# Kernel optimization log

Hardware: AMD Instinct MI355X
Metric: run time of the kernel (lower is better)

Reference implementation:

```python
"""Hybrid diffusion / flow-matching backbone: DEPTH layers of a parallel-head-group trunk over latent tokens with an un-noised context prefix.

Each layer: RMSNorm + adaLN modulation -> ONE combined input projection whose columns feed two head groups that read the same normalised input:
  (A) bidirectional HGRN2 gated linear recurrence with state expansion (4 heads, 128x128 state per head), chunkwise form, one scan per direction
      with its own forget-gate projection and learned per-layer lower bound; each latent scan starts from that direction's final context state;
  (B) chunked gMLP spatial gating unit (4 heads of 128 channels, a dense 128x128 position-mixing matrix per head, chunks of 128 positions).
Group outputs are concatenated into ONE output projection, gated residual add. Then RMSNorm + adaLN -> gated MLP with a depthwise 3x3 convolution over the latent grid
(centre row, width 3, on the context sequence) between up-projection and GELU, gated residual add. Final RMSNorm on the latent stream.

Inputs:  x (BATCH, SEQ, D_MODEL), c (BATCH, D_MODEL), ctx (BATCH, CTX_LEN, D_MODEL), c_ctx (D_MODEL,), per-layer stacked parameters.
Output:  latent stream (BATCH, SEQ, D_MODEL).
"""
import jax, jax.numpy as jnp
from jax import lax

D_MODEL = 1024
BATCH = 8
SEQ = 4096
DEPTH = 2

GRID_W = 64
CTX_LEN = 256
HG_DIM = 128
HG_WIDTH = D_MODEL // 2
HG_HEADS = HG_WIDTH // HG_DIM
MLP_WIDTH = D_MODEL - HG_WIDTH
MLP_HEADS = 4
MLP_DIM = MLP_WIDTH // MLP_HEADS
MLP_CHUNK = 128
SCAN_CHUNK = 32
MIX_WIDTH = HG_WIDTH + MLP_WIDTH
PROJ_WIDTH = 5 * HG_WIDTH + 2 * MLP_WIDTH
D_FF = 2816
CONV_W = 3
EPS = 1e-6


def rmsnorm(x, gain):
    xf = x.astype(jnp.float32)
    y = xf * lax.rsqrt(jnp.mean(xf * xf, axis=-1, keepdims=True) + EPS)
    return (y * gain.astype(jnp.float32)).astype(x.dtype)


def layernorm(x, gain, bias):
    xf = x.astype(jnp.float32)
    mu = jnp.mean(xf, axis=-1, keepdims=True)
    var = jnp.mean(jnp.square(xf - mu), axis=-1, keepdims=True)
    y = (xf - mu) * lax.rsqrt(var + EPS) * gain.astype(jnp.float32) + bias.astype(jnp.float32)
    return y.astype(x.dtype)


def modulate(h, shift, scale):
    return h * (1.0 + scale) + shift


def split_heads(a, n_heads):
    b, t, w = a.shape
    return a.reshape(b, t, n_heads, w // n_heads).transpose(0, 2, 1, 3)


def merge_heads(a):
    b, h, t, d = a.shape
    return a.transpose(0, 2, 1, 3).reshape(b, t, h * d)


def flip_t(a):
    return jnp.flip(a, axis=2)


def lower_bounds(logits):
    cum = jnp.cumsum(jax.nn.softmax(logits.astype(jnp.float32), axis=0), axis=0)
    return cum - cum[0:1]


def forget_gate(f_logit, lb, first):
    f = f_logit.astype(jnp.float32)
    if first:
        return jax.nn.log_sigmoid(f), jax.nn.sigmoid(-f)
    gate = lb + (1.0 - lb) * jax.nn.sigmoid(f)
    return jnp.log(gate), 1.0 - gate


def hgrn2_gates(p, lb_f, lb_b, first):
    w = HG_WIDTH
    logf_f, k_f = forget_gate(p[..., :w], lb_f, first)
    logf_b, k_b = forget_gate(p[..., w:2 * w], lb_b, first)
    v = p[..., 2 * w:3 * w].astype(jnp.float32)
    return tuple(split_heads(a, HG_HEADS) for a in (logf_f, k_f, logf_b, k_b, v))


def advance_state(h, k, v, b):
    b_last = b[:, :, -1:, :]
    return (jnp.exp(b_last)[:, :, 0, :, None] * h
            + jnp.einsum('bhsk,bhsv->bhkv', k * jnp.exp(b_last - b), v))


def chunk_gla(q, k, v, log_f, h0):
    """Chunkwise gated linear recurrence S_t = diag(f_t) S_{t-1} + k_t v_t^T, o_t = S_t^T q_t.
    q, k, log_f: (B,H,T,K); v: (B,H,T,V); h0: (B,H,K,V). Returns o (B,H,T,V), final state."""
    b_, h_, t, _ = q.shape
    n = t // SCAN_CHUNK

    def to_chunks(a):
        return jnp.moveaxis(a.reshape(b_, h_, n, SCAN_CHUNK, a.shape[-1]), 2, 0)

    mask = jnp.tril(jnp.ones((SCAN_CHUNK, SCAN_CHUNK), dtype=bool))[:, :, None]

    def step(h, blk):
        qc, kc, vc, gc = blk
        b = jnp.cumsum(gc, axis=2)
        o_inter = jnp.einsum('bhtk,bhkv->bhtv', qc * jnp.exp(b), h)
        diff = b[:, :, :, None, :] - b[:, :, None, :, :]
        decay = jnp.where(mask, jnp.exp(jnp.where(mask, diff, 0.0)), 0.0)
        scores = jnp.einsum('bhtk,bhsk,bhtsk->bhts', qc, kc, decay)
        o = o_inter + jnp.einsum('bhts,bhsv->bhtv', scores, vc)
        return advance_state(h, kc, vc, b), o

    h_end, o = lax.scan(step, h0, (to_chunks(q), to_chunks(k), to_chunks(v), to_chunks(log_f)))
    o = jnp.moveaxis(o, 0, 2).reshape(b_, h_, t, v.shape[-1])
    return o, h_end


def chunk_sgu(u, v, ln_g, ln_b, w_s, b_s):
    """gMLP spatial gating over chunks of MLP_CHUNK positions: gelu(u) * (W_s LN(gelu(v)) + b), bidirectional (dense W_s)."""
    bsz, t, _ = u.shape
    n = t // MLP_CHUNK
    u = jax.nn.gelu(u, approximate=False).reshape(bsz, n, MLP_CHUNK, MLP_HEADS, MLP_DIM)
    v = jax.nn.gelu(v, approximate=False).reshape(bsz, n, MLP_CHUNK, MLP_HEADS, MLP_DIM)
    v = layernorm(v, ln_g.reshape(MLP_HEADS, MLP_DIM), ln_b.reshape(MLP_HEADS, MLP_DIM))
    z = jnp.einsum('hpq,bnqhc->bnphc', w_s.astype(v.dtype), v) + jnp.transpose(b_s)[None, None, :, :, None]
    return (u * z).reshape(bsz, t, MLP_WIDTH)


def token_mixers(p, lb_f, lb_b, first, h0_f, h0_b, hg_gain, sgu_g, sgu_b, w_s, b_s):
    """Both head groups on one sequence. p: (B,T,PROJ_WIDTH). Returns (B,T,MIX_WIDTH), final fwd/bwd states."""
    w = HG_WIDTH
    logf_f, k_f, logf_b, k_b, v = hgrn2_gates(p, lb_f, lb_b, first)
    q = split_heads(jax.nn.silu(p[..., 3 * w:4 * w].astype(jnp.float32)), HG_HEADS) * (HG_DIM ** -0.5)
    o_f, h_f = chunk_gla(q, k_f, v, logf_f, h0_f)
    o_b, h_b = chunk_gla(flip_t(q), flip_t(k_b), flip_t(v), flip_t(logf_b), h0_b)
    o = rmsnorm(o_f + flip_t(o_b), hg_gain.reshape(HG_HEADS, 1, HG_DIM))
    o_hg = merge_heads(o).astype(p.dtype) * jax.nn.silu(p[..., 4 * w:5 * w])
    o_mlp = chunk_sgu(p[..., 5 * w:5 * w + MLP_WIDTH], p[..., 5 * w + MLP_WIDTH:], sgu_g, sgu_b, w_s, b_s)
    return jnp.concatenate([o_hg, o_mlp], axis=-1), h_f, h_b


def conv_ffn(h, w_up, taps, conv_b, w_down, rows):
    """Gated MLP with depthwise conv on the activation branch. rows=None: plain sequence (centre row of taps, width 3)."""
    a, g = jnp.split(h @ w_up, 2, axis=-1)
    bsz, t, f = g.shape
    if rows is None:
        g2, tp = g.reshape(bsz, 1, t, f), taps[1:2]
    else:
        g2, tp = g.reshape(bsz, rows, GRID_W, f), taps
    gc = lax.conv_general_dilated(g2, tp[:, :, None, :].astype(g.dtype), (1, 1), 'SAME',
                                  dimension_numbers=('NHWC', 'HWIO', 'NHWC'), feature_group_count=f)
    gc = gc.reshape(bsz, t, f) + conv_b
    return (a * jax.nn.gelu(gc, approximate=False)) @ w_down


def setup_inputs(seed: int = 0) -> dict:
    key = jax.random.key(seed)
    ks = jax.random.split(key, 22)
    nrm = jax.random.normal
    L, D, F = DEPTH, D_MODEL, D_FF
    return {
        "x": nrm(ks[0], (BATCH, SEQ, D), jnp.float32),
        "c": nrm(ks[1], (BATCH, D), jnp.float32),
        "ctx": nrm(ks[2], (BATCH, CTX_LEN, D), jnp.float32),
        "c_ctx": nrm(ks[3], (D,), jnp.float32),
        "w_ada": nrm(ks[4], (L, D, 6 * D), jnp.float32) * (0.5 * D ** -0.5),
        "b_ada": nrm(ks[5], (L, 6 * D), jnp.float32) * 0.02,
        "norm_mix": 1.0 + 0.1 * nrm(ks[6], (L, D), jnp.float32),
        "norm_ffn": 1.0 + 0.1 * nrm(ks[7], (L, D), jnp.float32),
        "w_in": nrm(ks[8], (L, D, PROJ_WIDTH), jnp.float32) * D ** -0.5,
        "lb_logits_fwd": nrm(ks[9], (L, HG_WIDTH), jnp.float32),
        "lb_logits_bwd": nrm(ks[10], (L, HG_WIDTH), jnp.float32),
        "hg_norm": 1.0 + 0.1 * nrm(ks[11], (L, HG_WIDTH), jnp.float32),
        "sgu_norm_g": 1.0 + 0.1 * nrm(ks[12], (L, MLP_WIDTH), jnp.float32),
        "sgu_norm_b": 0.02 * nrm(ks[13], (L, MLP_WIDTH), jnp.float32),
        "w_spatial": nrm(ks[14], (L, MLP_HEADS, MLP_CHUNK, MLP_CHUNK), jnp.float32) * MLP_CHUNK ** -0.5,
        "b_spatial": 1.0 + 0.1 * nrm(ks[15], (L, MLP_HEADS, MLP_CHUNK), jnp.float32),
        "w_out": nrm(ks[16], (L, MIX_WIDTH, D), jnp.float32) * MIX_WIDTH ** -0.5,
        "w_up": nrm(ks[17], (L, D, 2 * F), jnp.float32) * D ** -0.5,
        "conv_w": nrm(ks[18], (L, CONV_W, CONV_W, F), jnp.float32) / CONV_W,
        "conv_b": 0.02 * nrm(ks[19], (L, F), jnp.float32),
        "w_down": nrm(ks[20], (L, F, D), jnp.float32) * F ** -0.5,
        "norm_final": 1.0 + 0.1 * nrm(ks[21], (D,), jnp.float32),
    }


def reference(x, c, ctx, c_ctx, w_ada, b_ada, norm_mix, norm_ffn, w_in, lb_logits_fwd, lb_logits_bwd,
              hg_norm, sgu_norm_g, sgu_norm_b, w_spatial, b_spatial, w_out, w_up, conv_w, conv_b, w_down,
              norm_final):
    w = HG_WIDTH
    rows = x.shape[1] // GRID_W
    bsz = x.shape[0]
    lb_f_all = lower_bounds(lb_logits_fwd)
    lb_b_all = lower_bounds(lb_logits_bwd)
    ada = jnp.einsum('bd,lde->lbe', jax.nn.silu(c), w_ada) + b_ada[:, None, :]
    ada_c = jnp.einsum('d,lde->le', jax.nn.silu(c_ctx), w_ada) + b_ada
    h0 = jnp.zeros((bsz, HG_HEADS, HG_DIM, HG_DIM), jnp.float32)
    xc = ctx
    for l in range(DEPTH):
        first, last = l == 0, l == DEPTH - 1
        sh1, sc1, g1, sh2, sc2, g2 = (m[:, None, :] for m in jnp.split(ada[l], 6, axis=-1))
        csh1, csc1, cg1, csh2, csc2, cg2 = jnp.split(ada_c[l], 6, axis=-1)
        lb_f, lb_b = lb_f_all[l], lb_b_all[l]
        mix_args = (hg_norm[l], sgu_norm_g[l], sgu_norm_b[l], w_spatial[l], b_spatial[l])

        hc = modulate(rmsnorm(xc, norm_mix[l]), csh1, csc1)
        if last:
            logf_f, k_f, logf_b, k_b, vc = hgrn2_gates(hc @ w_in[l][:, :3 * w], lb_f, lb_b, first)
            hf_c = advance_state(h0, k_f, vc, jnp.cumsum(logf_f, axis=2))
            hb_c = advance_state(h0, flip_t(k_b), flip_t(vc), jnp.cumsum(flip_t(logf_b), axis=2))
        else:
            oc, hf_c, hb_c = token_mixers(hc @ w_in[l], lb_f, lb_b, first, h0, h0, *mix_args)

        h = modulate(rmsnorm(x, norm_mix[l]), sh1, sc1)
        o, _, _ = token_mixers(h @ w_in[l], lb_f, lb_b, first, hf_c, hb_c, *mix_args)
        x = x + g1 * (o @ w_out[l])
        h2 = modulate(rmsnorm(x, norm_ffn[l]), sh2, sc2)
        x = x + g2 * conv_ffn(h2, w_up[l], conv_w[l], conv_b[l], w_down[l], rows)

        if not last:
            xc = xc + cg1 * (oc @ w_out[l])
            hc2 = modulate(rmsnorm(xc, norm_ffn[l]), csh2, csc2)
            xc = xc + cg2 * conv_ffn(hc2, w_up[l], conv_w[l], conv_b[l], w_down[l], None)
    return rmsnorm(x, norm_final)
```

## Files before the change

### kernel.hip

```cpp
#include <hip/hip_runtime.h>
#include <hip/hip_cooperative_groups.h>
#include <cstdio>
namespace cg = cooperative_groups;

#define LAS __attribute__((address_space(3)))
typedef unsigned short bf16_t;
typedef short bf16x8 __attribute__((ext_vector_type(8)));
typedef float f32x4 __attribute__((ext_vector_type(4)));
typedef float f32x2 __attribute__((ext_vector_type(2)));
typedef unsigned u32x4 __attribute__((ext_vector_type(4)));
typedef unsigned u32x2 __attribute__((ext_vector_type(2)));
typedef __bf16 bf2_t __attribute__((ext_vector_type(2)));

constexpr int D = 1024, NB = 8, SEQ = 4096, DEPTH = 2, CTXL = 256;
constexpr int NLAT = NB * SEQ;
constexpr int NCTX = NB * CTXL;
constexpr int NROW = NLAT + NCTX;
constexpr int PW = 3584, FF = 2816, UPW = 2 * FF;
constexpr float EPS = 1e-6f;

constexpr size_t WS_WIN = 0;
constexpr size_t WS_WOUT = WS_WIN + (size_t)DEPTH * PW * D * 2;
constexpr size_t WS_WUP = WS_WOUT + (size_t)DEPTH * D * D * 2;
constexpr size_t WS_WDOWN = WS_WUP + (size_t)DEPTH * UPW * D * 2;
constexpr size_t WS_WSP = WS_WDOWN + (size_t)DEPTH * D * FF * 2;
constexpr size_t WS_ADA = WS_WSP + (size_t)DEPTH * 4 * 128 * 128 * 2;
constexpr size_t WS_LB = WS_ADA + (size_t)DEPTH * 9 * 6144 * 4;
constexpr size_t WS_XC = WS_LB + 2 * 512 * 4;
constexpr size_t WS_H = WS_XC + (size_t)NCTX * D * 4;
constexpr size_t WS_BIG = WS_H + (size_t)NROW * D * 2;
constexpr size_t WS_OFB = WS_BIG + (size_t)NROW * PW * 2;
constexpr size_t WS_QB = WS_OFB + 2 * (size_t)NROW * 512 * 2;
constexpr size_t WS_DS = WS_BIG + (size_t)NROW * UPW * 2;
constexpr size_t WS_END = WS_DS + (size_t)64 * 136 * 128 * 4;

struct Params {
    const float* in[22];
    float* out;
    unsigned char* ws;
};

__device__ __forceinline__ unsigned pk_bf16(float a, float b) { f32x2 v = {a, b}; bf2_t r = __builtin_convertvector(v, bf2_t); return __builtin_bit_cast(unsigned, r); }
__device__ __forceinline__ float bf_lo(unsigned u) { return __uint_as_float(u << 16); }
__device__ __forceinline__ float bf_hi(unsigned u) { return __uint_as_float(u & 0xffff0000u); }
__device__ __forceinline__ float bf1(bf16_t u) { return __uint_as_float(((unsigned)u) << 16); }
__device__ __forceinline__ bf16_t to_bf1(float a) { return (bf16_t)(pk_bf16(a, 0.f) & 0xffffu); }
__device__ __forceinline__ float fast_rcp(float x) { return __builtin_amdgcn_rcpf(x); }
__device__ __forceinline__ float gelu_f(float v) {
    const float av = fabsf(v), t = fast_rcp(av * 0.2316418882f + 1.0f);
    float q = t * 0.5307027145f + (-0.7265760135f); q = q * t + 0.7107068705f; q = q * t + (-0.142248368f); q = q * t + 0.127414796f; q = q * t;
    const float e = __builtin_amdgcn_exp2f((v * v) * (-0.72134752044f));
    const float m = v * (q * e);
    return v < 0.f ? m : v - m;
}
__device__ __forceinline__ int opaque_tid() { int t = threadIdx.x; asm volatile("" : "+v"(t)); return t; }
__device__ __forceinline__ float silu_f(float x) { return x * fast_rcp(1.0f + __expf(-x)); }

namespace pg8 {
constexpr int BM = 256, BK = 64, HALF = 128, HTB = HALF * BK * 2, STAGE_BYTES = 8 * HTB, NXCD = 8, WGM = 8;
__host__ __device__ __forceinline__ int lds_byte(int r, int c) { const int st = (r >> 4) * 2 + (c >> 5), rr = r & 15, cc = c & 31, ob = rr * 64 + cc * 2; return st * 1024 + (ob ^ (((ob >> 9) & 1) << 5)); }
__host__ __device__ __forceinline__ void stage_rc(int b, int& R, int& C) { const int st = b / 1024, sb = b % 1024, swz = sb ^ (((sb >> 9) & 1) << 5); R = (st >> 1) * 16 + swz / 64; C = (st & 1) * 32 + (swz % 64) / 2; }
__host__ __device__ __forceinline__ int perm32(int rho) { const int n = rho >> 4, i = rho & 15; return 8 * (i >> 2) + 4 * n + (i & 3); }
struct Unit { int pm, pn; };
struct Gemm { const bf16_t* A; const bf16_t* Bt; int M, N, K; };
struct StaticOrder {
    int nM, nN, nwg, G, c;
    __device__ void init(int M, int N, int G_, int c_) { nM = M / BM; nN = N / BM; nwg = nM * nN; G = G_; c = c_; }
// ... 175 lines not shown
        } else if (job < J_TR) {
            const int j = job - J_ADA, l = j / NT_L; int r = j % NT_L;
            const float* src; bf16_t* dst; int K, N;
            if (r < 896) { src = p.in[8] + (size_t)l * D * PW; dst = (bf16_t*)(p.ws + WS_WIN) + (size_t)l * PW * D; K = D; N = PW; }
            else if (r < 1152) { r -= 896; src = p.in[16] + (size_t)l * D * D; dst = (bf16_t*)(p.ws + WS_WOUT) + (size_t)l * D * D; K = D; N = D; }
            else if (r < 2560) { r -= 1152; src = p.in[17] + (size_t)l * D * UPW; dst = (bf16_t*)(p.ws + WS_WUP) + (size_t)l * UPW * D; K = D; N = UPW; }
            else { r -= 2560; src = p.in[20] + (size_t)l * FF * D; dst = (bf16_t*)(p.ws + WS_WDOWN) + (size_t)l * D * FF; K = FF; N = D; }
            const int ntn = N >> 6, kt = r / ntn, nt = r % ntn;
            LAS float* tile = (LAS float*)lds;
            { const int kk = tid >> 3, n8 = (tid & 7) * 8; const float* sp = src + (size_t)(kt * 64 + kk) * N + nt * 64 + n8;
              const f32x4 a = *(const f32x4*)sp, b = *(const f32x4*)(sp + 4);
              LAS float* tp = tile + kk * 65 + n8; tp[0] = a[0]; tp[1] = a[1]; tp[2] = a[2]; tp[3] = a[3]; tp[4] = b[0]; tp[5] = b[1]; tp[6] = b[2]; tp[7] = b[3]; }
            __syncthreads();
            { const int nn = tid >> 3, k8 = (tid & 7) * 8; float v[8];
#pragma unroll
              for (int i = 0; i < 8; ++i) v[i] = tile[(k8 + i) * 65 + nn];
              u32x4 w; w.x = pk_bf16(v[0], v[1]); w.y = pk_bf16(v[2], v[3]); w.z = pk_bf16(v[4], v[5]); w.w = pk_bf16(v[6], v[7]);
              *(u32x4*)(dst + (size_t)(nt * 64 + nn) * K + kt * 64 + k8) = w; }
            __syncthreads();
        } else if (job < J_WSP) {
            const int j = job - J_TR; const size_t i0 = (size_t)j * 4096 + tid * 8;
            const f32x4 a = *(const f32x4*)(p.in[14] + i0), b = *(const f32x4*)(p.in[14] + i0 + 4);
            u32x4 w; w.x = pk_bf16(a[0], a[1]); w.y = pk_bf16(a[2], a[3]); w.z = pk_bf16(b[0], b[1]); w.w = pk_bf16(b[2], b[3]);
            *(u32x4*)((bf16_t*)(p.ws + WS_WSP) + i0) = w;
        } else {
            for (int i = tid; i < 1024; i += 512) { const int dir = i >> 9, c = i & 511; const float* lg = dir ? p.in[10] : p.in[9];
                const float l0 = lg[c], l1 = lg[512 + c]; ((float*)(p.ws + WS_LB))[i] = 1.0f / (1.0f + expf(l0 - l1)); }
        }
    }
}

__device__ void phase_norm(const float* xl, const float* xc, const float* gain, const float* ada_l, int shift_idx, int nrows, bf16_t* H) {
    const int tid_ = opaque_tid(); const int wave = tid_ >> 6, lane = tid_ & 63;
    for (int row = blockIdx.x * 8 + wave; row < nrows; row += gridDim.x * 8) {
        const float* src; const float* mod;
        if (row < NLAT) { src = xl + (size_t)row * D; mod = ada_l + (size_t)(row >> 12) * 6144; } else { src = xc + (size_t)(row - NLAT) * D; mod = ada_l + (size_t)8 * 6144; }
        f32x4 v[4]; float ss = 0.f;
#pragma unroll
        for (int j = 0; j < 4; ++j) { v[j] = *(const f32x4*)(src + j * 256 + lane * 4); ss += v[j][0] * v[j][0] + v[j][1] * v[j][1] + v[j][2] * v[j][2] + v[j][3] * v[j][3]; }
#pragma unroll
        for (int o = 32; o > 0; o >>= 1) ss += __shfl_xor(ss, o);
        const float rs = rsqrtf(ss * (1.0f / D) + EPS);
#pragma unroll
        for (int j = 0; j < 4; ++j) { const int d = j * 256 + lane * 4;
            const f32x4 g = *(const f32x4*)(gain + d), sh = *(const f32x4*)(mod + shift_idx * 1024 + d), sc = *(const f32x4*)(mod + (shift_idx + 1) * 1024 + d);
            f32x4 y = v[j] * rs * g; y = y * (sc + 1.0f) + sh;
            u32x2 w; w.x = pk_bf16(y[0], y[1]); w.y = pk_bf16(y[2], y[3]);
            *(u32x2*)(H + (size_t)row * D + d) = w; }
    }
}
__device__ void phase_final(float* x, const float* gain) {
    const int tid_ = opaque_tid(); const int wave = tid_ >> 6, lane = tid_ & 63;
    for (int row = blockIdx.x * 8 + wave; row < NLAT; row += gridDim.x * 8) {
        float* src = x + (size_t)row * D;
        f32x4 v[4]; float ss = 0.f;
#pragma unroll
        for (int j = 0; j < 4; ++j) { v[j] = *(const f32x4*)(src + j * 256 + lane * 4); ss += v[j][0] * v[j][0] + v[j][1] * v[j][1] + v[j][2] * v[j][2] + v[j][3] * v[j][3]; }
#pragma unroll
        for (int o = 32; o > 0; o >>= 1) ss += __shfl_xor(ss, o);
        const float rs = rsqrtf(ss * (1.0f / D) + EPS);
#pragma unroll
        for (int j = 0; j < 4; ++j) { const int d = j * 256 + lane * 4; const f32x4 g = *(const f32x4*)(gain + d); *(f32x4*)(src + d) = v[j] * rs * g; }
    }
}

constexpr int QS_ST = 136, KT_ST = 40;
constexpr int P1_QS = 0, P1_KH = P1_QS + 32 * QS_ST * 2, P1_VT = P1_KH + 32 * QS_ST * 2, P1_KT = P1_VT + 128 * KT_ST * 2, P1_AW = P1_KT + 128 * KT_ST * 2;
constexpr int NCH = 8 + 128;

template <int CTRL, int RMASK> __device__ __forceinline__ float dpp_mul(float x) {
    const int t = __builtin_amdgcn_update_dpp(0x3f800000, __builtin_bit_cast(int, x), CTRL, RMASK, 0xf, false);
    return x * __builtin_bit_cast(float, t);
}
__device__ __forceinline__ float cumprod32(float x) {
    x = dpp_mul<0x111, 0xf>(x); x = dpp_mul<0x112, 0xf>(x); x = dpp_mul<0x114, 0xf>(x); x = dpp_mul<0x118, 0xf>(x);
    x = dpp_mul<0x142, 0xa>(x);
    return x;
}

__device__ void prep_item(const Params& p, int l, int item, LAS unsigned char* lds) {
    const int tid = opaque_tid(), w = tid >> 6, lane = tid & 63;
    const int tau = lane & 31, kh = lane >> 5, k0 = 16 * w + 8 * kh, l15 = lane & 15, q4 = lane >> 4;
    const int ci = item % NCH, bh = item / NCH, h = bh & 3, b = bh >> 2;
    const int R0 = ci < 8 ? NLAT + b * 256 + 32 * ci : b * 4096 + 32 * (ci - 8);
    bf16_t* P = (bf16_t*)(p.ws + WS_BIG);
    const bool first = (l == 0);
    const bool want_out = first || ci >= 8;
    LAS bf16_t* Qs = (LAS bf16_t*)(lds + P1_QS); LAS bf16_t* Kh = (LAS bf16_t*)(lds + P1_KH);
    LAS bf16_t* Vt = (LAS bf16_t*)(lds + P1_VT); LAS bf16_t* Kt = (LAS bf16_t*)(lds + P1_KT);
    LAS bf16_t* Aw = (LAS bf16_t*)(lds + P1_AW) + w * 32 * KT_ST;
    for (int i = lane; i < 32 * KT_ST / 2; i += 64) ((LAS unsigned*)Aw)[i] = 0u;
    u32x4 rf0, rq0, rv0, rf1, rq1, rv1;
    { const bf16_t* rp = P + (size_t)(R0 + tau) * PW; rf0 = *(const u32x4*)(rp + h * 128 + k0); rq0 = *(const u32x4*)(rp + 1536 + h * 128 + k0); rv0 = *(const u32x4*)(rp + 1024 + h * 128 + k0); }
    { const bf16_t* rp = P + (size_t)(R0 + 31 - tau) * PW; rf1 = *(const u32x4*)(rp + 512 + h * 128 + k0); rq1 = *(const u32x4*)(rp + 1536 + h * 128 + k0); rv1 = *(const u32x4*)(rp + 1024 + h * 128 + k0); }
    asm volatile("s_waitcnt vmcnt(0)" ::: "memory");
// ... 38 lines not shown
                a00 = __builtin_amdgcn_mfma_f32_16x16x32_bf16(qn0, kh0, a00, 0, 0, 0);
                a10 = __builtin_amdgcn_mfma_f32_16x16x32_bf16(qn1, kh0, a10, 0, 0, 0);
                a11 = __builtin_amdgcn_mfma_f32_16x16x32_bf16(qn1, kh1, a11, 0, 0, 0);
            }
#pragma unroll
            for (int i = 0; i < 4; ++i) { const int t = 4 * q4 + i; const bool keep = l15 <= t;
                Aw[t * KT_ST + l15] = to_bf1(keep ? a00[i] : 0.f);
                Aw[(16 + t) * KT_ST + l15] = to_bf1(a10[i]);
                Aw[(16 + t) * KT_ST + 16 + l15] = to_bf1(keep ? a11[i] : 0.f); }
            asm volatile("s_waitcnt lgkmcnt(0)" ::: "memory");
            const bf16x8 vf = *(const LAS bf16x8*)(Vt + (16 * w + l15) * KT_ST + 8 * q4);
            bf16_t* OFB = (bf16_t*)(p.ws + WS_OFB) + (size_t)dir * NROW * 512;
#pragma unroll
            for (int mt = 0; mt < 2; ++mt) {
                const bf16x8 af = *(const LAS bf16x8*)(Aw + (16 * mt + l15) * KT_ST + 8 * q4);
                const f32x4 o = __builtin_amdgcn_mfma_f32_16x16x32_bf16(vf, af, (f32x4){0.f, 0.f, 0.f, 0.f}, 0, 0, 0);
                const int tl = 16 * mt + l15, tok = dir ? 31 - tl : tl;
                u32x2 wv; wv.x = pk_bf16(o[0], o[1]); wv.y = pk_bf16(o[2], o[3]);
                *(u32x2*)(OFB + (size_t)(R0 + tok) * 512 + h * 128 + 16 * w + 4 * q4) = wv;
            }
        }
        { const int k = tid >> 2, part = tid & 3;
          const u32x4 kv = *(const LAS u32x4*)(Kt + k * KT_ST + 8 * part);
          bf16_t* dst = P + (size_t)(R0 + (k >> 2)) * PW + h * 128 + (k & 3) * 32 + part * 8;
          *(u32x4*)(dst + dir * 512) = kv;
          if (dir == 0) { const u32x4 vv = *(const LAS u32x4*)(Vt + k * KT_ST + 8 * part); *(u32x4*)(dst + 1024) = vv; } }
        __syncthreads();
    };
    one_dir(0, rf0, rq0, rv0);
    one_dir(1, rf1, rq1, rv1);
}

constexpr int SC_QS = 0, SC_KT = SC_QS + 32 * QS_ST * 2, SC_VT = SC_KT + 128 * KT_ST * 2, SC_DS = SC_VT + 128 * KT_ST * 2, SC_BUF = SC_DS + 512;
__device__ void scan_chain(const Params& p, int l, int chain, LAS unsigned char* lds) {
    const int tid = opaque_tid(), w = tid >> 6, lane = tid & 63, l15 = lane & 15, q4 = lane >> 4;
    const int dir = chain & 1, h = (chain >> 1) & 3, b = chain >> 3;
    const bf16_t* P = (const bf16_t*)(p.ws + WS_BIG);
    bf16_t* OFB = (bf16_t*)(p.ws + WS_OFB) + (size_t)dir * NROW * 512;
    const float* DS = (const float*)(p.ws + WS_DS) + (size_t)chain * NCH * 128;
    const bool first = (l == 0);
    auto chunk_of = [&](int s) -> int { return dir ? (s < 8 ? 7 - s : 143 - s) : s; };
    auto row0_of = [&](int c) -> int { return c < 8 ? NLAT + b * 256 + 32 * c : b * 4096 + 32 * (c - 8); };
    const int qrow = tid >> 4, qseg = tid & 15, kk_ = tid >> 2, kpart = tid & 3;
    u32x4 rq, rk, rv, nq, nk, nv; f32x4 rd, nd; u32x2 oi[2], noi[2];
    rd = nd = (f32x4){0.f, 0.f, 0.f, 0.f};
    auto load_raw = [&](int s, u32x4& q, u32x4& k, u32x4& v, f32x4& d, u32x2 (&o)[2]) {
        const int c = chunk_of(s), R0 = row0_of(c);
        if (dir == 0) q = *(const u32x4*)(P + (size_t)(R0 + qrow) * PW + 1536 + h * 128 + qseg * 8);
        else q = *(const u32x4*)((const bf16_t*)(p.ws + WS_QB) + (size_t)(R0 + qrow) * 512 + h * 128 + qseg * 8);
        const bf16_t* kp = P + (size_t)(R0 + (kk_ >> 2)) * PW + h * 128 + (kk_ & 3) * 32 + kpart * 8;
        k = *(const u32x4*)(kp + dir * 512); v = *(const u32x4*)(kp + 1024);
        if (tid < 32) d = *(const f32x4*)(DS + (size_t)c * 128 + tid * 4);
#pragma unroll
        for (int mt = 0; mt < 2; ++mt) { const int tok = 16 * mt + l15;
            o[mt] = *(const u32x2*)(OFB + (size_t)(R0 + tok) * 512 + h * 128 + 16 * w + 4 * q4); }
    };
    auto stage = [&](int buf, const u32x4& q, const u32x4& k, const u32x4& v, const f32x4& d) {
        LAS unsigned char* base = lds + buf * SC_BUF;
        *(LAS u32x4*)((LAS bf16_t*)(base + SC_QS) + qrow * QS_ST + qseg * 8) = q;
        *(LAS u32x4*)((LAS bf16_t*)(base + SC_KT) + kk_ * KT_ST + kpart * 8) = k;
        *(LAS u32x4*)((LAS bf16_t*)(base + SC_VT) + kk_ * KT_ST + kpart * 8) = v;
        if (tid < 32) *(LAS f32x4*)((LAS float*)(base + SC_DS) + tid * 4) = d;
    };
    f32x4 S[8];
#pragma unroll
    for (int j = 0; j < 8; ++j) S[j] = (f32x4){0.f, 0.f, 0.f, 0.f};
    load_raw(0, rq, rk, rv, rd, oi);
    stage(0, rq, rk, rv, rd);
    load_raw(1, rq, rk, rv, rd, noi);
    __syncthreads();
    for (int s = 0; s < NCH; ++s) {
        u32x2 n2oi[2]; n2oi[0] = n2oi[1] = (u32x2){0u, 0u};
        if (s + 2 < NCH) load_raw(s + 2, nq, nk, nv, nd, n2oi);
        if (s + 1 < NCH) stage((s + 1) & 1, rq, rk, rv, rd);
        {
            LAS unsigned char* base = lds + (s & 1) * SC_BUF;
            LAS bf16_t* Qs = (LAS bf16_t*)(base + SC_QS); LAS bf16_t* Kt = (LAS bf16_t*)(base + SC_KT); LAS bf16_t* Vt = (LAS bf16_t*)(base + SC_VT); LAS float* dS = (LAS float*)(base + SC_DS);
            f32x4 o[2]; o[0] = (f32x4){0.f, 0.f, 0.f, 0.f}; o[1] = o[0];
#pragma unroll
            for (int kb = 0; kb < 4; ++kb) {
                u32x4 sb; sb.x = pk_bf16(S[2 * kb][0], S[2 * kb][1]); sb.y = pk_bf16(S[2 * kb][2], S[2 * kb][3]); sb.z = pk_bf16(S[2 * kb + 1][0], S[2 * kb + 1][1]); sb.w = pk_bf16(S[2 * kb + 1][2], S[2 * kb + 1][3]);
                const bf16x8 sfr = __builtin_bit_cast(bf16x8, sb);
#pragma unroll
                for (int mt = 0; mt < 2; ++mt) {
                    const LAS bf16_t* qp = Qs + (16 * mt + l15) * QS_ST + 32 * kb + 4 * q4;
                    const u32x2 lo = *(const LAS u32x2*)qp, hi = *(const LAS u32x2*)(qp + 16);
                    u32x4 av; av.x = lo.x; av.y = lo.y; av.z = hi.x; av.w = hi.y;
                    o[mt] = __builtin_amdgcn_mfma_f32_16x16x32_bf16(sfr, __builtin_bit_cast(bf16x8, av), o[mt], 0, 0, 0);
                }
            }
            const bf16x8 vf = *(const LAS bf16x8*)(Vt + (16 * w + l15) * KT_ST + 8 * q4);
#pragma unroll
            for (int j = 0; j < 8; ++j) {
                const f32x4 dv = *(const LAS f32x4*)(dS + 16 * j + 4 * q4);
                const bf16x8 kf = *(const LAS bf16x8*)(Kt + (16 * j + l15) * KT_ST + 8 * q4);
                S[j] = __builtin_amdgcn_mfma_f32_16x16x32_bf16(kf, vf, S[j] * dv, 0, 0, 0);
            }
            const int c = chunk_of(s);
            if (first || c >= 8) {
                const int R0 = row0_of(c);
#pragma unroll
                for (int mt = 0; mt < 2; ++mt) { const int tok = 16 * mt + l15;
                    u32x2 wv; wv.x = pk_bf16(o[mt][0] + bf_lo(oi[mt].x), o[mt][1] + bf_hi(oi[mt].x)); wv.y = pk_bf16(o[mt][2] + bf_lo(oi[mt].y), o[mt][3] + bf_hi(oi[mt].y));
                    *(u32x2*)(OFB + (size_t)(R0 + tok) * 512 + h * 128 + 16 * w + 4 * q4) = wv; }
            }
        }
        __syncthreads();
        rq = nq; rk = nk; rv = nv; rd = nd; oi[0] = noi[0]; oi[1] = noi[1]; noi[0] = n2oi[0]; noi[1] = n2oi[1];
    }
}

constexpr int SG_ST = 136;
__device__ void sgu_tile(const Params& p, int l, int tile, LAS unsigned char* lds) {
    const int tid = opaque_tid(), w = tid >> 6, lane = tid & 63, l15 = lane & 15, q4 = lane >> 4;
    const int h = tile & 3, rowbase = (tile >> 2) * 128;
    const bf16_t* P = (const bf16_t*)(p.ws + WS_BIG);
    bf16_t* O = (bf16_t*)(p.ws + WS_H);
    LAS bf16_t* Vt = (LAS bf16_t*)lds;
    {
        const int q = tid >> 2, cgp = tid & 3;
        const bf16_t* vp = P + (size_t)(rowbase + q) * PW + 3072 + 128 * h + 32 * cgp;
        float g[32];
#pragma unroll
        for (int i = 0; i < 4; ++i) { const u32x4 r = *(const u32x4*)(vp + 8 * i);
#pragma unroll
            for (int j = 0; j < 4; ++j) { g[8 * i + 2 * j] = gelu_f(bf_lo(r[j])); g[8 * i + 2 * j + 1] = gelu_f(bf_hi(r[j])); } }
        float s = 0.f;
#pragma unroll
        for (int i = 0; i < 32; ++i) s += g[i];
        s += __shfl_xor(s, 1); s += __shfl_xor(s, 2);
        const float mu = s * (1.0f / 128.f);
        float vs = 0.f;
#pragma unroll
        for (int i = 0; i < 32; ++i) { const float d = g[i] - mu; vs += d * d; }
        vs += __shfl_xor(vs, 1); vs += __shfl_xor(vs, 2);
        const float rstd = rsqrtf(vs * (1.0f / 128.f) + EPS);
        const float* lng = p.in[12] + l * 512 + h * 128 + 32 * cgp; const float* lnb = p.in[13] + l * 512 + h * 128 + 32 * cgp;
#pragma unroll
        for (int i = 0; i < 32; ++i) { const float y = (g[i] - mu) * rstd * lng[i] + lnb[i]; Vt[(32 * cgp + i) * SG_ST + q] = to_bf1(y); }
    }
    __syncthreads();
    {
// ... 76 lines not shown
        const bf16_t* gp = Gup + (size_t)tok0 * FF + f0;
        u32x4 L[3], M[3], R[3];
        { const bool v = c0 > 0;
          L[0] = (v && up) ? *(const u32x4*)(gp - (size_t)65 * FF) : zero; L[1] = v ? *(const u32x4*)(gp - (size_t)FF) : zero; L[2] = (v && dn) ? *(const u32x4*)(gp + (size_t)63 * FF) : zero; }
        M[0] = up ? *(const u32x4*)(gp - (size_t)64 * FF) : zero; M[1] = *(const u32x4*)gp; M[2] = dn ? *(const u32x4*)(gp + (size_t)64 * FF) : zero;
#pragma unroll 4
        for (int i = 0; i < 16; ++i) {
            const bf16_t* np = gp + (size_t)(i + 1) * FF;
            const bool v = (c0 + i + 1) < W;
            R[0] = (v && up) ? *(const u32x4*)(np - (size_t)64 * FF) : zero; R[1] = v ? *(const u32x4*)np : zero; R[2] = (v && dn) ? *(const u32x4*)(np + (size_t)64 * FF) : zero;
            float acc[8];
#pragma unroll
            for (int j = 0; j < 8; ++j) acc[j] = bias[j];
#pragma unroll
            for (int rr = 0; rr < 3; ++rr) {
#pragma unroll
                for (int j = 0; j < 4; ++j) {
                    acc[2 * j] += bf_lo(L[rr][j]) * tp[rr * 3 + 0][2 * j] + bf_lo(M[rr][j]) * tp[rr * 3 + 1][2 * j] + bf_lo(R[rr][j]) * tp[rr * 3 + 2][2 * j];
                    acc[2 * j + 1] += bf_hi(L[rr][j]) * tp[rr * 3 + 0][2 * j + 1] + bf_hi(M[rr][j]) * tp[rr * 3 + 1][2 * j + 1] + bf_hi(R[rr][j]) * tp[rr * 3 + 2][2 * j + 1];
                }
            }
            bf16_t* ap = Aup + (size_t)(tok0 + i) * FF + f0;
            const u32x4 av = *(const u32x4*)ap;
            u32x4 wv;
#pragma unroll
            for (int j = 0; j < 4; ++j) wv[j] = pk_bf16(bf_lo(av[j]) * gelu_f(acc[2 * j]), bf_hi(av[j]) * gelu_f(acc[2 * j + 1]));
            *(u32x4*)ap = wv;
#pragma unroll
            for (int rr = 0; rr < 3; ++rr) { L[rr] = M[rr]; M[rr] = R[rr]; }
        }
    }
}

__global__ void __launch_bounds__(512, 2) fwd_megakernel(Params p) {
    extern __shared__ __attribute__((aligned(16))) unsigned char shm[];
    LAS unsigned char* lds = (LAS unsigned char*)shm;
    cg::grid_group grid = cg::this_grid();
    const int G = gridDim.x, bid = blockIdx.x;
    float* XC = (float*)(p.ws + WS_XC);
    bf16_t* H = (bf16_t*)(p.ws + WS_H);
    bf16_t* BIG = (bf16_t*)(p.ws + WS_BIG);
    const float* ADA = (const float*)(p.ws + WS_ADA);

    phase_prep(p, lds);
    grid.sync();
    for (int l = 0; l < DEPTH; ++l) {
        const bool last = (l == DEPTH - 1);
        const float* ada_l = ADA + (size_t)l * 9 * 6144;
        const float* xl = (l == 0) ? p.in[0] : p.out;
        const float* xc = (l == 0) ? p.in[2] : XC;
        const int Mfull = last ? NLAT : NROW;
        phase_norm(xl, xc, p.in[6] + l * D, ada_l, 0, NROW, H);
        grid.sync();
        { pg8::StaticOrder S; S.init(NROW, PW, G, bid);
          pg8::EpiBf16 E{BIG, PW, 0, 0};
          pg8::gemm_phase(lds, pg8::Gemm{H, (const bf16_t*)(p.ws + WS_WIN) + (size_t)l * PW * D, NROW, PW, D}, S, E); }
        grid.sync();
        for (int it = bid; it < 32 * NCH; it += G) prep_item(p, l, it, lds);
        grid.sync();
        phase_mixer(p, l, lds);
        grid.sync();
        phase_combine(p, l, Mfull);
        grid.sync();
        { pg8::StaticOrder S; S.init(Mfull, D, G, bid);
          pg8::EpiRes E{xl, p.out, xc, XC, ada_l + 2 * 1024};
          pg8::gemm_phase(lds, pg8::Gemm{H, (const bf16_t*)(p.ws + WS_WOUT) + (size_t)l * D * D, Mfull, D, D}, S, E); }
        grid.sync();
        phase_norm(p.out, XC, p.in[7] + l * D, ada_l, 3, Mfull, H);
        grid.sync();
        { pg8::StaticOrder S; S.init(Mfull, UPW, G, bid);
          pg8::EpiBf16 E{BIG, FF, FF, (size_t)NROW * FF};
          pg8::gemm_phase(lds, pg8::Gemm{H, (const bf16_t*)(p.ws + WS_WUP) + (size_t)l * UPW * D, Mfull, UPW, D}, S, E); }
        grid.sync();
        phase_conv(p, l, Mfull);
        grid.sync();
        { pg8::StaticOrder S; S.init(Mfull, D, G, bid);
          pg8::EpiRes E{p.out, p.out, XC, XC, ada_l + 5 * 1024};
          pg8::gemm_phase(lds, pg8::Gemm{BIG, (const bf16_t*)(p.ws + WS_WDOWN) + (size_t)l * D * FF, Mfull, D, FF}, S, E); }
        grid.sync();
    }
    phase_final(p.out, p.in[21]);
}

extern "C" void kernel_launch(void* const* d_in, const int* in_sizes, int n_in, void* d_out, int out_size, void* d_ws, size_t ws_size, hipStream_t stream) {
    constexpr int LDS_BYTES = 131072;
    static int grid_blocks = 0;
    if (!grid_blocks) {
        int dev = 0, cus = 0, per_cu = 0;
        (void)hipGetDevice(&dev);
        (void)hipDeviceGetAttribute(&cus, hipDeviceAttributeMultiprocessorCount, dev);
        (void)hipFuncSetAttribute((const void*)fwd_megakernel, hipFuncAttributeMaxDynamicSharedMemorySize, LDS_BYTES);
        (void)hipOccupancyMaxActiveBlocksPerMultiprocessor(&per_cu, (const void*)fwd_megakernel, 512, LDS_BYTES);
        if (per_cu < 1) per_cu = 1;
        grid_blocks = cus * per_cu;
        if (ws_size < WS_END) fprintf(stderr, "workspace too small: %zu < %zu\n", ws_size, (size_t)WS_END);
    }
    Params p{};
    for (int i = 0; i < 22; ++i) p.in[i] = (const float*)d_in[i];
    p.out = (float*)d_out; p.ws = (unsigned char*)d_ws;
    void* args[] = {&p};
    hipError_t e = hipLaunchCooperativeKernel((const void*)fwd_megakernel, dim3(grid_blocks), dim3(512), args, LDS_BYTES, stream);
    if (e != hipSuccess) fprintf(stderr, "cooperative launch failed: %s (grid %d)\n", hipGetErrorString(e), grid_blocks);
}
```

Baseline: 3.920 ms.

## Replace grid syncs with hierarchical XCD barrier, deepen scan prefetch, unroll norm rows

Swaps every cooperative-groups grid.sync for a custom two-level barrier. Blocks first count up within their XCD, then one representative per XCD joins a top-level counter; a spin cap and timeout flag guard against deadlock. The scan chain now prefetches raw chunk data four steps ahead through a rotating register set, hoists LDS fragment loads ahead of the MFMAs, and always writes its output chunk instead of checking the first/context condition. The norm and final-norm phases handle two rows per wave to expose more memory-level parallelism. The changes add a memset per launch and more register pressure, and rely on atomics with the right memory scope for correctness.

```diff
diff --git a/kernel.hip b/kernel.hip
--- a/kernel.hip
+++ b/kernel.hip
@@ -32,7 +32,8 @@
 constexpr size_t WS_OFB = WS_BIG + (size_t)NROW * PW * 2;
 constexpr size_t WS_QB = WS_OFB + 2 * (size_t)NROW * 512 * 2;
 constexpr size_t WS_DS = WS_BIG + (size_t)NROW * UPW * 2;
-constexpr size_t WS_END = WS_DS + (size_t)64 * 136 * 128 * 4;
+constexpr size_t WS_BAR = WS_DS + (size_t)64 * 136 * 128 * 4;
+constexpr size_t WS_END = WS_BAR + 16384;
 
 struct Params {
     const float* in[22];
@@ -274,35 +275,52 @@
 
 __device__ void phase_norm(const float* xl, const float* xc, const float* gain, const float* ada_l, int shift_idx, int nrows, bf16_t* H) {
     const int tid_ = opaque_tid(); const int wave = tid_ >> 6, lane = tid_ & 63;
-    for (int row = blockIdx.x * 8 + wave; row < nrows; row += gridDim.x * 8) {
-        const float* src; const float* mod;
-        if (row < NLAT) { src = xl + (size_t)row * D; mod = ada_l + (size_t)(row >> 12) * 6144; } else { src = xc + (size_t)(row - NLAT) * D; mod = ada_l + (size_t)8 * 6144; }
-        f32x4 v[4]; float ss = 0.f;
-#pragma unroll
-        for (int j = 0; j < 4; ++j) { v[j] = *(const f32x4*)(src + j * 256 + lane * 4); ss += v[j][0] * v[j][0] + v[j][1] * v[j][1] + v[j][2] * v[j][2] + v[j][3] * v[j][3]; }
-#pragma unroll
-        for (int o = 32; o > 0; o >>= 1) ss += __shfl_xor(ss, o);
-        const float rs = rsqrtf(ss * (1.0f / D) + EPS);
-#pragma unroll
-        for (int j = 0; j < 4; ++j) { const int d = j * 256 + lane * 4;
-            const f32x4 g = *(const f32x4*)(gain + d), sh = *(const f32x4*)(mod + shift_idx * 1024 + d), sc = *(const f32x4*)(mod + (shift_idx + 1) * 1024 + d);
-            f32x4 y = v[j] * rs * g; y = y * (sc + 1.0f) + sh;
-            u32x2 w; w.x = pk_bf16(y[0], y[1]); w.y = pk_bf16(y[2], y[3]);
-            *(u32x2*)(H + (size_t)row * D + d) = w; }
+    for (int row = (blockIdx.x * 8 + wave) * 2; row < nrows; row += gridDim.x * 16) {
+        const float* src[2]; const float* mod[2];
+#pragma unroll
+        for (int u = 0; u < 2; ++u) { const int r = row + u;
+            if (r < NLAT) { src[u] = xl + (size_t)r * D; mod[u] = ada_l + (size_t)(r >> 12) * 6144; } else { src[u] = xc + (size_t)(r - NLAT) * D; mod[u] = ada_l + (size_t)8 * 6144; } }
+        f32x4 v[2][4];
+#pragma unroll
+        for (int u = 0; u < 2; ++u)
+#pragma unroll
+            for (int j = 0; j < 4; ++j) v[u][j] = *(const f32x4*)(src[u] + j * 256 + lane * 4);
+#pragma unroll
+        for (int u = 0; u < 2; ++u) {
+            float ss = 0.f;
+#pragma unroll
+            for (int j = 0; j < 4; ++j) ss += v[u][j][0] * v[u][j][0] + v[u][j][1] * v[u][j][1] + v[u][j][2] * v[u][j][2] + v[u][j][3] * v[u][j][3];
+#pragma unroll
+            for (int o = 32; o > 0; o >>= 1) ss += __shfl_xor(ss, o);
+            const float rs = rsqrtf(ss * (1.0f / D) + EPS);
+#pragma unroll
+            for (int j = 0; j < 4; ++j) { const int d = j * 256 + lane * 4;
+                const f32x4 g = *(const f32x4*)(gain + d), sh = *(const f32x4*)(mod[u] + shift_idx * 1024 + d), sc = *(const f32x4*)(mod[u] + (shift_idx + 1) * 1024 + d);
+                f32x4 y = v[u][j] * rs * g; y = y * (sc + 1.0f) + sh;
+                u32x2 wv; wv.x = pk_bf16(y[0], y[1]); wv.y = pk_bf16(y[2], y[3]);
+                *(u32x2*)(H + (size_t)(row + u) * D + d) = wv; }
+        }
     }
 }
 __device__ void phase_final(float* x, const float* gain) {
     const int tid_ = opaque_tid(); const int wave = tid_ >> 6, lane = tid_ & 63;
-    for (int row = blockIdx.x * 8 + wave; row < NLAT; row += gridDim.x * 8) {
-        float* src = x + (size_t)row * D;
-        f32x4 v[4]; float ss = 0.f;
-#pragma unroll
-        for (int j = 0; j < 4; ++j) { v[j] = *(const f32x4*)(src + j * 256 + lane * 4); ss += v[j][0] * v[j][0] + v[j][1] * v[j][1] + v[j][2] * v[j][2] + v[j][3] * v[j][3]; }
-#pragma unroll
-        for (int o = 32; o > 0; o >>= 1) ss += __shfl_xor(ss, o);
-        const float rs = rsqrtf(ss * (1.0f / D) + EPS);
-#pragma unroll
-        for (int j = 0; j < 4; ++j) { const int d = j * 256 + lane * 4; const f32x4 g = *(const f32x4*)(gain + d); *(f32x4*)(src + d) = v[j] * rs * g; }
+    for (int row = (blockIdx.x * 8 + wave) * 2; row < NLAT; row += gridDim.x * 16) {
+        f32x4 v[2][4];
+#pragma unroll
+        for (int u = 0; u < 2; ++u)
+#pragma unroll
+            for (int j = 0; j < 4; ++j) v[u][j] = *(const f32x4*)(x + (size_t)(row + u) * D + j * 256 + lane * 4);
+#pragma unroll
+        for (int u = 0; u < 2; ++u) {
+            float ss = 0.f;
+#pragma unroll
+            for (int j = 0; j < 4; ++j) ss += v[u][j][0] * v[u][j][0] + v[u][j][1] * v[u][j][1] + v[u][j][2] * v[u][j][2] + v[u][j][3] * v[u][j][3];
+#pragma unroll
+            for (int o = 32; o > 0; o >>= 1) ss += __shfl_xor(ss, o);
+            const float rs = rsqrtf(ss * (1.0f / D) + EPS);
+#pragma unroll
+            for (int j = 0; j < 4; ++j) { const int d = j * 256 + lane * 4; const f32x4 g = *(const f32x4*)(gain + d); *(f32x4*)(x + (size_t)(row + u) * D + d) = v[u][j] * rs * g; }
+        }
     }
 }
 
@@ -407,6 +425,7 @@
 }
 
 constexpr int SC_QS = 0, SC_KT = SC_QS + 32 * QS_ST * 2, SC_VT = SC_KT + 128 * KT_ST * 2, SC_DS = SC_VT + 128 * KT_ST * 2, SC_BUF = SC_DS + 512;
+struct RawSet { u32x4 q, k, v; f32x4 d; u32x2 o0, o1; };
 __device__ void scan_chain(const Params& p, int l, int chain, LAS unsigned char* lds) {
     const int tid = opaque_tid(), w = tid >> 6, lane = tid & 63, l15 = lane & 15, q4 = lane >> 4;
     const int dir = chain & 1, h = (chain >> 1) & 3, b = chain >> 3;
@@ -417,72 +436,73 @@
     auto chunk_of = [&](int s) -> int { return dir ? (s < 8 ? 7 - s : 143 - s) : s; };
     auto row0_of = [&](int c) -> int { return c < 8 ? NLAT + b * 256 + 32 * c : b * 4096 + 32 * (c - 8); };
     const int qrow = tid >> 4, qseg = tid & 15, kk_ = tid >> 2, kpart = tid & 3;
-    u32x4 rq, rk, rv, nq, nk, nv; f32x4 rd, nd; u32x2 oi[2], noi[2];
-    rd = nd = (f32x4){0.f, 0.f, 0.f, 0.f};
-    auto load_raw = [&](int s, u32x4& q, u32x4& k, u32x4& v, f32x4& d, u32x2 (&o)[2]) {
+    const bf16_t* qbase = dir ? (const bf16_t*)(p.ws + WS_QB) + h * 128 + qseg * 8 : P + 1536 + h * 128 + qseg * 8;
+    const int qpitch = dir ? 512 : PW;
+    const int dlane = tid & 31;
+    auto load_raw = [&](int s, RawSet& r) {
         const int c = chunk_of(s), R0 = row0_of(c);
-        if (dir == 0) q = *(const u32x4*)(P + (size_t)(R0 + qrow) * PW + 1536 + h * 128 + qseg * 8);
-        else q = *(const u32x4*)((const bf16_t*)(p.ws + WS_QB) + (size_t)(R0 + qrow) * 512 + h * 128 + qseg * 8);
+        r.q = *(const u32x4*)(qbase + (size_t)(R0 + qrow) * qpitch);
         const bf16_t* kp = P + (size_t)(R0 + (kk_ >> 2)) * PW + h * 128 + (kk_ & 3) * 32 + kpart * 8;
-        k = *(const u32x4*)(kp + dir * 512); v = *(const u32x4*)(kp + 1024);
-        if (tid < 32) d = *(const f32x4*)(DS + (size_t)c * 128 + tid * 4);
-#pragma unroll
-        for (int mt = 0; mt < 2; ++mt) { const int tok = 16 * mt + l15;
-            o[mt] = *(const u32x2*)(OFB + (size_t)(R0 + tok) * 512 + h * 128 + 16 * w + 4 * q4); }
+        r.k = *(const u32x4*)(kp + dir * 512); r.v = *(const u32x4*)(kp + 1024);
+        r.d = *(const f32x4*)(DS + (size_t)c * 128 + dlane * 4);
+        const bf16_t* op = OFB + (size_t)(R0 + l15) * 512 + h * 128 + 16 * w + 4 * q4;
+        r.o0 = *(const u32x2*)op; r.o1 = *(const u32x2*)(op + 16 * 512);
     };
-    auto stage = [&](int buf, const u32x4& q, const u32x4& k, const u32x4& v, const f32x4& d) {
+    auto stage = [&](int buf, const RawSet& r) {
         LAS unsigned char* base = lds + buf * SC_BUF;
-        *(LAS u32x4*)((LAS bf16_t*)(base + SC_QS) + qrow * QS_ST + qseg * 8) = q;
-        *(LAS u32x4*)((LAS bf16_t*)(base + SC_KT) + kk_ * KT_ST + kpart * 8) = k;
-        *(LAS u32x4*)((LAS bf16_t*)(base + SC_VT) + kk_ * KT_ST + kpart * 8) = v;
-        if (tid < 32) *(LAS f32x4*)((LAS float*)(base + SC_DS) + tid * 4) = d;
+        *(LAS u32x4*)((LAS bf16_t*)(base + SC_QS) + qrow * QS_ST + qseg * 8) = r.q;
+        *(LAS u32x4*)((LAS bf16_t*)(base + SC_KT) + kk_ * KT_ST + kpart * 8) = r.k;
+        *(LAS u32x4*)((LAS bf16_t*)(base + SC_VT) + kk_ * KT_ST + kpart * 8) = r.v;
+        *(LAS f32x4*)((LAS float*)(base + SC_DS) + dlane * 4) = r.d;
     };
     f32x4 S[8];
 #pragma unroll
     for (int j = 0; j < 8; ++j) S[j] = (f32x4){0.f, 0.f, 0.f, 0.f};
-    load_raw(0, rq, rk, rv, rd, oi);
-    stage(0, rq, rk, rv, rd);
-    load_raw(1, rq, rk, rv, rd, noi);
+    auto compute = [&](int s, const u32x2 oi0, const u32x2 oi1) {
+        LAS unsigned char* base = lds + (s & 1) * SC_BUF;
+        LAS bf16_t* Qs = (LAS bf16_t*)(base + SC_QS); LAS bf16_t* Kt = (LAS bf16_t*)(base + SC_KT); LAS bf16_t* Vt = (LAS bf16_t*)(base + SC_VT); LAS float* dS = (LAS float*)(base + SC_DS);
+        bf16x8 qf[4][2], kf[8]; f32x4 dv[8];
+#pragma unroll
+        for (int kb = 0; kb < 4; ++kb)
+#pragma unroll
+            for (int mt = 0; mt < 2; ++mt) {
+                const LAS bf16_t* qp = Qs + (16 * mt + l15) * QS_ST + 32 * kb + 4 * q4;
+                const u32x2 lo = *(const LAS u32x2*)qp, hi = *(const LAS u32x2*)(qp + 16);
+                u32x4 av; av.x = lo.x; av.y = lo.y; av.z = hi.x; av.w = hi.y; qf[kb][mt] = __builtin_bit_cast(bf16x8, av);
+            }
+        const bf16x8 vf = *(const LAS bf16x8*)(Vt + (16 * w + l15) * KT_ST + 8 * q4);
+#pragma unroll
+        for (int j = 0; j < 8; ++j) { dv[j] = *(const LAS f32x4*)(dS + 16 * j + 4 * q4); kf[j] = *(const LAS bf16x8*)(Kt + (16 * j + l15) * KT_ST + 8 * q4); }
+        __builtin_amdgcn_sched_barrier(0);
+        f32x4 o[2]; o[0] = (f32x4){0.f, 0.f, 0.f, 0.f}; o[1] = o[0];
+#pragma unroll
+        for (int kb = 0; kb < 4; ++kb) {
+            u32x4 sb; sb.x = pk_bf16(S[2 * kb][0], S[2 * kb][1]); sb.y = pk_bf16(S[2 * kb][2], S[2 * kb][3]); sb.z = pk_bf16(S[2 * kb + 1][0], S[2 * kb + 1][1]); sb.w = pk_bf16(S[2 * kb + 1][2], S[2 * kb + 1][3]);
+            const bf16x8 sfr = __builtin_bit_cast(bf16x8, sb);
+            o[0] = __builtin_amdgcn_mfma_f32_16x16x32_bf16(sfr, qf[kb][0], o[0], 0, 0, 0);
+            o[1] = __builtin_amdgcn_mfma_f32_16x16x32_bf16(sfr, qf[kb][1], o[1], 0, 0, 0);
+        }
+#pragma unroll
+        for (int j = 0; j < 8; ++j) S[j] = __builtin_amdgcn_mfma_f32_16x16x32_bf16(kf[j], vf, S[j] * dv[j], 0, 0, 0);
+        const int c = chunk_of(s);
+        bf16_t* op = OFB + (size_t)(row0_of(c) + l15) * 512 + h * 128 + 16 * w + 4 * q4;
+        u32x2 w0, w1;
+        w0.x = pk_bf16(o[0][0] + bf_lo(oi0.x), o[0][1] + bf_hi(oi0.x)); w0.y = pk_bf16(o[0][2] + bf_lo(oi0.y), o[0][3] + bf_hi(oi0.y));
+        w1.x = pk_bf16(o[1][0] + bf_lo(oi1.x), o[1][1] + bf_hi(oi1.x)); w1.y = pk_bf16(o[1][2] + bf_lo(oi1.y), o[1][3] + bf_hi(oi1.y));
+        *(u32x2*)op = w0; *(u32x2*)(op + 16 * 512) = w1;
+    };
+    RawSet r0, r1, r2, r3;
+    load_raw(0, r0); load_raw(1, r1); load_raw(2, r2); load_raw(3, r3);
+    stage(0, r0);
     __syncthreads();
-    for (int s = 0; s < NCH; ++s) {
-        u32x2 n2oi[2]; n2oi[0] = n2oi[1] = (u32x2){0u, 0u};
-        if (s + 2 < NCH) load_raw(s + 2, nq, nk, nv, nd, n2oi);
-        if (s + 1 < NCH) stage((s + 1) & 1, rq, rk, rv, rd);
-        {
-            LAS unsigned char* base = lds + (s & 1) * SC_BUF;
-            LAS bf16_t* Qs = (LAS bf16_t*)(base + SC_QS); LAS bf16_t* Kt = (LAS bf16_t*)(base + SC_KT); LAS bf16_t* Vt = (LAS bf16_t*)(base + SC_VT); LAS float* dS = (LAS float*)(base + SC_DS);
-            f32x4 o[2]; o[0] = (f32x4){0.f, 0.f, 0.f, 0.f}; o[1] = o[0];
-#pragma unroll
-            for (int kb = 0; kb < 4; ++kb) {
-                u32x4 sb; sb.x = pk_bf16(S[2 * kb][0], S[2 * kb][1]); sb.y = pk_bf16(S[2 * kb][2], S[2 * kb][3]); sb.z = pk_bf16(S[2 * kb + 1][0], S[2 * kb + 1][1]); sb.w = pk_bf16(S[2 * kb + 1][2], S[2 * kb + 1][3]);
-                const bf16x8 sfr = __builtin_bit_cast(bf16x8, sb);
-#pragma unroll
-                for (int mt = 0; mt < 2; ++mt) {
-                    const LAS bf16_t* qp = Qs + (16 * mt + l15) * QS_ST + 32 * kb + 4 * q4;
-                    const u32x2 lo = *(const LAS u32x2*)qp, hi = *(const LAS u32x2*)(qp + 16);
-                    u32x4 av; av.x = lo.x; av.y = lo.y; av.z = hi.x; av.w = hi.y;
-                    o[mt] = __builtin_amdgcn_mfma_f32_16x16x32_bf16(sfr, __builtin_bit_cast(bf16x8, av), o[mt], 0, 0, 0);
-                }
-            }
-            const bf16x8 vf = *(const LAS bf16x8*)(Vt + (16 * w + l15) * KT_ST + 8 * q4);
-#pragma unroll
-            for (int j = 0; j < 8; ++j) {
-                const f32x4 dv = *(const LAS f32x4*)(dS + 16 * j + 4 * q4);
-                const bf16x8 kf = *(const LAS bf16x8*)(Kt + (16 * j + l15) * KT_ST + 8 * q4);
-                S[j] = __builtin_amdgcn_mfma_f32_16x16x32_bf16(kf, vf, S[j] * dv, 0, 0, 0);
-            }
-            const int c = chunk_of(s);
-            if (first || c >= 8) {
-                const int R0 = row0_of(c);
-#pragma unroll
-                for (int mt = 0; mt < 2; ++mt) { const int tok = 16 * mt + l15;
-                    u32x2 wv; wv.x = pk_bf16(o[mt][0] + bf_lo(oi[mt].x), o[mt][1] + bf_hi(oi[mt].x)); wv.y = pk_bf16(o[mt][2] + bf_lo(oi[mt].y), o[mt][3] + bf_hi(oi[mt].y));
-                    *(u32x2*)(OFB + (size_t)(R0 + tok) * 512 + h * 128 + 16 * w + 4 * q4) = wv; }
-            }
-        }
-        __syncthreads();
-        rq = nq; rk = nk; rv = nv; rd = nd; oi[0] = noi[0]; oi[1] = noi[1]; noi[0] = n2oi[0]; noi[1] = n2oi[1];
-    }
+#define SC_STEP(S_, CUR, NXT) do { const int s_ = (S_); const u32x2 oi0 = CUR.o0, oi1 = CUR.o1; \
+        load_raw(s_ + 4 < NCH ? s_ + 4 : NCH - 1, CUR); \
+        stage((s_ + 1) & 1, NXT); \
+        compute(s_, oi0, oi1); __syncthreads(); } while (0)
+    for (int s = 0; s < NCH; s += 4) {
+        SC_STEP(s, r0, r1); SC_STEP(s + 1, r1, r2); SC_STEP(s + 2, r2, r3); SC_STEP(s + 3, r3, r0);
+    }
+#undef SC_STEP
 }
 
 constexpr int SG_ST = 136;
@@ -625,10 +645,75 @@
     }
 }
 
+#define XB_TMO      128
+#define XB_XCNT(j)  (256  + 64 * (j))
+#define XB_XSUB(j)  (1280 + 64 * (j))
+#define XB_XGEN(j)  (2304 + 64 * (j))
+#define XB_TOP      3328
+#define XB_TOPGEN   3392
+#define XCD_BAR_WORDS 3456
+#define XB_SPIN_CAP (1u << 20)
+__device__ __forceinline__ unsigned xb_ld(unsigned* p)              { return __hip_atomic_load(p, __ATOMIC_RELAXED, __HIP_MEMORY_SCOPE_AGENT); }
+__device__ __forceinline__ unsigned xb_add(unsigned* p, unsigned v) { return __hip_atomic_fetch_add(p, v, __ATOMIC_RELAXED, __HIP_MEMORY_SCOPE_AGENT); }
+__device__ __forceinline__ unsigned xb_xcc_id() { return (unsigned)__builtin_amdgcn_s_getreg((3 << 11) | 20) & 0xFu; }
+#define XB_SPIN(cond, bar) do { unsigned _sp = 0; while (cond) { __builtin_amdgcn_s_sleep(1); \
+    if ((++_sp & 255u) == 0u) { if (xb_ld(&(bar)[XB_TMO])) break; if (_sp > XB_SPIN_CAP) { atomicAdd(&(bar)[XB_TMO], 1u); break; } } } } while (0)
+struct XcdBarrier { unsigned* bar; unsigned x; volatile LAS unsigned* st; };
+__device__ __forceinline__ XcdBarrier xcd_barrier_post(unsigned* bar, volatile LAS unsigned* st) {
+    XcdBarrier b; b.bar = bar; b.x = xb_xcc_id(); b.st = st;
+    if (threadIdx.x == 0) (void)xb_add(&bar[XB_XCNT(b.x)], 1u);
+    return b;
+}
+__device__ __forceinline__ void xcd_barrier_complete(unsigned* bar, unsigned x, unsigned& nloc, unsigned& nx) {
+    const unsigned G = gridDim.x * gridDim.y * gridDim.z;
+    unsigned sum, cnt, mine, sp = 0u;
+    for (;;) {
+        sum = 0u; cnt = 0u; mine = 0u;
+#pragma unroll
+        for (unsigned j = 0; j < 16; ++j) { const unsigned c = xb_ld(&bar[XB_XCNT(j)]); sum += c; cnt += (c > 0u) ? 1u : 0u; mine = (j == x) ? c : mine; }
+        if (sum == G) break;
+        __builtin_amdgcn_s_sleep(1);
+        if ((++sp & 255u) == 0u) { if (xb_ld(&bar[XB_TMO])) break; if (sp > XB_SPIN_CAP) { atomicAdd(&bar[XB_TMO], 1u); break; } }
+    }
+    nloc = mine > 0u ? mine : 1u; nx = cnt > 0u ? cnt : 1u;
+}
+__device__ __forceinline__ void xcd_barrier(const XcdBarrier& b) {
+    asm volatile("s_waitcnt vmcnt(0)" ::: "memory");
+    __syncthreads();
+    if (threadIdx.x == 0) {
+        unsigned* bar = b.bar;
+        __builtin_amdgcn_s_waitcnt(0);
+        unsigned nloc = b.st[0], nx = b.st[1];
+        if (nloc == 0u) { xcd_barrier_complete(bar, b.x, nloc, nx); b.st[0] = nloc; b.st[1] = nx; }
+        const unsigned old = xb_add(&bar[XB_XSUB(b.x)], 1u);
+        const unsigned gen = old / nloc;
+        if (old + 1u == (gen + 1u) * nloc) {
+            __builtin_amdgcn_fence(__ATOMIC_RELEASE, "agent");
+            asm volatile("s_waitcnt vmcnt(0)" ::: "memory");
+            const unsigned og = xb_add(&bar[XB_TOP], 1u);
+            const unsigned tg = og / nx;
+            if (og + 1u == (tg + 1u) * nx) xb_add(&bar[XB_TOPGEN], 1u);
+            else XB_SPIN(xb_ld(&bar[XB_TOPGEN]) == tg, bar);
+            __builtin_amdgcn_fence(__ATOMIC_ACQUIRE, "agent");
+            xb_add(&bar[XB_XGEN(b.x)], 1u);
+            asm volatile("s_waitcnt vmcnt(0)" ::: "memory");
+        } else {
+            XB_SPIN(xb_ld(&bar[XB_XGEN(b.x)]) == gen, bar);
+            __builtin_amdgcn_fence(__ATOMIC_ACQUIRE, "agent");
+            asm volatile("s_waitcnt vmcnt(0)" ::: "memory");
+        }
+    }
+    __syncthreads();
+}
+
 __global__ void __launch_bounds__(512, 2) fwd_megakernel(Params p) {
     extern __shared__ __attribute__((aligned(16))) unsigned char shm[];
     LAS unsigned char* lds = (LAS unsigned char*)shm;
     cg::grid_group grid = cg::this_grid();
+    __shared__ uint4 xb_words;
+    if (threadIdx.x == 0) xb_words = make_uint4(0u, 0u, 0u, 0u);
+    __syncthreads();
+    const XcdBarrier xb = xcd_barrier_post((unsigned*)(p.ws + WS_BAR), (volatile LAS unsigned*)&xb_words);
     const int G = gridDim.x, bid = blockIdx.x;
     float* XC = (float*)(p.ws + WS_XC);
     bf16_t* H = (bf16_t*)(p.ws + WS_H);
@@ -644,33 +729,33 @@
         const float* xc = (l == 0) ? p.in[2] : XC;
         const int Mfull = last ? NLAT : NROW;
         phase_norm(xl, xc, p.in[6] + l * D, ada_l, 0, NROW, H);
-        grid.sync();
+        xcd_barrier(xb);
         { pg8::StaticOrder S; S.init(NROW, PW, G, bid);
           pg8::EpiBf16 E{BIG, PW, 0, 0};
           pg8::gemm_phase(lds, pg8::Gemm{H, (const bf16_t*)(p.ws + WS_WIN) + (size_t)l * PW * D, NROW, PW, D}, S, E); }
-        grid.sync();
+        xcd_barrier(xb);
         for (int it = bid; it < 32 * NCH; it += G) prep_item(p, l, it, lds);
-        grid.sync();
+        xcd_barrier(xb);
         phase_mixer(p, l, lds);
-        grid.sync();
+        xcd_barrier(xb);
         phase_combine(p, l, Mfull);
-        grid.sync();
+        xcd_barrier(xb);
         { pg8::StaticOrder S; S.init(Mfull, D, G, bid);
           pg8::EpiRes E{xl, p.out, xc, XC, ada_l + 2 * 1024};
           pg8::gemm_phase(lds, pg8::Gemm{H, (const bf16_t*)(p.ws + WS_WOUT) + (size_t)l * D * D, Mfull, D, D}, S, E); }
-        grid.sync();
+        xcd_barrier(xb);
         phase_norm(p.out, XC, p.in[7] + l * D, ada_l, 3, Mfull, H);
-        grid.sync();
+        xcd_barrier(xb);
         { pg8::StaticOrder S; S.init(Mfull, UPW, G, bid);
           pg8::EpiBf16 E{BIG, FF, FF, (size_t)NROW * FF};
           pg8::gemm_phase(lds, pg8::Gemm{H, (const bf16_t*)(p.ws + WS_WUP) + (size_t)l * UPW * D, Mfull, UPW, D}, S, E); }
-        grid.sync();
+        xcd_barrier(xb);
         phase_conv(p, l, Mfull);
-        grid.sync();
+        xcd_barrier(xb);
         { pg8::StaticOrder S; S.init(Mfull, D, G, bid);
           pg8::EpiRes E{p.out, p.out, XC, XC, ada_l + 5 * 1024};
           pg8::gemm_phase(lds, pg8::Gemm{BIG, (const bf16_t*)(p.ws + WS_WDOWN) + (size_t)l * D * FF, Mfull, D, FF}, S, E); }
-        grid.sync();
+        xcd_barrier(xb);
     }
     phase_final(p.out, p.in[21]);
 }
@@ -691,6 +776,7 @@
     Params p{};
     for (int i = 0; i < 22; ++i) p.in[i] = (const float*)d_in[i];
     p.out = (float*)d_out; p.ws = (unsigned char*)d_ws;
+    (void)hipMemsetAsync((unsigned char*)d_ws + WS_BAR, 0, XCD_BAR_WORDS * 4, stream);
     void* args[] = {&p};
     hipError_t e = hipLaunchCooperativeKernel((const void*)fwd_megakernel, dim3(grid_blocks), dim3(512), args, LDS_BYTES, stream);
     if (e != hipSuccess) fprintf(stderr, "cooperative launch failed: %s (grid %d)\n", hipGetErrorString(e), grid_blocks);
```

Result: faster. 3.567 ms (-9.0%).
